# Kernel optimization log

Hardware: AMD Instinct MI355X
Metric: run time of the kernel (lower is better)

Reference implementation:

```python
import functools
import jax, jax.numpy as jnp
from jax import lax

D_MODEL = 1024
BATCH = 2
SEQ = 8192
DEPTH = 2
DEC_BATCH = 128
DEC_SEQ = 4
PAST_LEN = 16384

HEAD_DIM = 64
MIX_WIDTH = D_MODEL
MEM_HEADS = 4
MEM_WIDTH = MEM_HEADS * HEAD_DIM
MAIN_WIDTH = MIX_WIDTH - MEM_WIDTH
RWKV_HEADS = MAIN_WIDTH // HEAD_DIM
DECAY_LORA = 64
AAA_LORA = 64
GATE_LORA = 128
RWKV_COLS = 3 * MAIN_WIDTH + DECAY_LORA + AAA_LORA + GATE_LORA
A_IN_COLS = RWKV_COLS + MEM_WIDTH
SWA_Q_HEADS = MAIN_WIDTH // HEAD_DIM
SWA_KV_HEADS = 4
SWA_GROUP = SWA_Q_HEADS // SWA_KV_HEADS
KV_WIDTH = SWA_KV_HEADS * HEAD_DIM
WINDOW = 128
BLOCK = 128
N_MEM = 256
D_FF = 4 * D_MODEL
N_A = DEPTH // 2
N_B = DEPTH - N_A
ROPE_THETA = 10000.0
NORM_EPS = 1e-6
LNX_EPS = 6.4e-4
L2_EPS = 1e-12
ATTN_SCALE = HEAD_DIM ** -0.5


def rms_norm(x, g):
    xf = x.astype(jnp.float32)
    y = xf * lax.rsqrt(jnp.mean(xf * xf, axis=-1, keepdims=True) + NORM_EPS)
    return (y * g.astype(jnp.float32)).astype(x.dtype)


def rope(x, pos):
    half = HEAD_DIM // 2
    freqs = jnp.power(ROPE_THETA, -jnp.arange(half, dtype=jnp.float32) / half)
    ang = pos.astype(jnp.float32)[:, None] * freqs[None, :]
    cos, sin = jnp.cos(ang)[:, None, :], jnp.sin(ang)[:, None, :]
    xf = x.astype(jnp.float32)
    x1, x2 = xf[..., :half], xf[..., half:]
    return jnp.concatenate([x1 * cos - x2 * sin, x2 * cos + x1 * sin], axis=-1).astype(x.dtype)


def wkv_scan(r, w, k, v, a, b, S0):
    def step(S, inp):
        r_t, w_t, k_t, v_t, a_t, b_t = inp
        sa = jnp.einsum('bhij,bhj->bhi', S, a_t)
        S = S * w_t[:, :, None, :] + sa[..., None] * b_t[:, :, None, :] + v_t[..., None] * k_t[:, :, None, :]
        return S, jnp.einsum('bhij,bhj->bhi', S, r_t)
    xs = tuple(jnp.moveaxis(t, 1, 0) for t in (r, w, k, v, a, b))
    S, ys = lax.scan(step, S0, xs)
    return jnp.moveaxis(ys, 0, 1), S


def rwkv_time_mix(p, shift_prev, wkv_prev, mu, w_w2, w0, w_a2, a0, w_g2, k_k, k_a, r_k, lnx_w, lnx_b):
    B, T, _ = p.shape
    f32 = jnp.float32
    pf = p.astype(f32)
    prev = jnp.concatenate([shift_prev.astype(f32)[:, None], pf[:, :-1]], axis=1)
    ps = pf + (prev - pf) * mu.astype(f32)
    i1, i2, i3 = MAIN_WIDTH, 2 * MAIN_WIDTH, 3 * MAIN_WIDTH
    i4, i5 = i3 + DECAY_LORA, i3 + DECAY_LORA + AAA_LORA
    r, k, v, wd, ad, gd = jnp.split(ps, [i1, i2, i3, i4, i5], axis=-1)
    w_log = -jax.nn.softplus(-(w0.astype(f32) + jnp.tanh(wd) @ w_w2.astype(f32))) - 0.5
    decay = jnp.exp(-jnp.exp(w_log))
    a = jax.nn.sigmoid(a0.astype(f32) + ad @ w_a2.astype(f32))
    g = jax.nn.sigmoid(gd) @ w_g2.astype(f32)
    hs = lambda t: t.reshape(B, T, RWKV_HEADS, HEAD_DIM)
    kk = hs(k * k_k.astype(f32))
    kk = kk / jnp.maximum(jnp.linalg.norm(kk, axis=-1, keepdims=True), L2_EPS)
    k = k * (1.0 + (a - 1.0) * k_a.astype(f32))
    r_h, k_h, v_h, a_h = hs(r), hs(k), hs(v), hs(a)
    y, wkv = wkv_scan(r_h, hs(decay), k_h, v_h, -kk, kk * a_h, wkv_prev.astype(f32))
    mean = jnp.mean(y, axis=-1, keepdims=True)
    var = jnp.mean(jnp.square(y - mean), axis=-1, keepdims=True)
    y = ((y - mean) * lax.rsqrt(var + LNX_EPS)).reshape(B, T, MAIN_WIDTH) * lnx_w.astype(f32) + lnx_b.astype(f32)
    bonus = jnp.sum(r_h * k_h * r_k.astype(f32), axis=-1, keepdims=True) * v_h
    out = (y + bonus.reshape(B, T, MAIN_WIDTH)) * g
    return out.astype(p.dtype), p[:, -1], wkv.astype(wkv_prev.dtype)


def memory_kv(mem, g_norm, w_kv, g_knorm):
    B, M, _ = mem.shape
    kv = rms_norm(mem, g_norm) @ w_kv
    k = rms_norm(kv[..., :MEM_WIDTH].reshape(B, M, MEM_HEADS, HEAD_DIM), g_knorm)
    v = kv[..., MEM_WIDTH:].reshape(B, M, MEM_HEADS, HEAD_DIM)
    return k, v


def memory_attention(q, g_qnorm, mem_k, mem_v):
    B, T, _ = q.shape
    qh = rms_norm(q.reshape(B, T, MEM_HEADS, HEAD_DIM), g_qnorm)
    s = jnp.einsum('bthd,bmhd->bhtm', qh, mem_k, preferred_element_type=jnp.float32) * ATTN_SCALE
    p = jax.nn.softmax(s, axis=-1).astype(mem_v.dtype)
    return jnp.einsum('bhtm,bmhd->bthd', p, mem_v).reshape(B, T, MEM_WIDTH)


def sink_attention(q, k, v, mask, sinks):
    s = jnp.einsum('...qhgd,...khd->...hgqk', q, k, preferred_element_type=jnp.float32) * ATTN_SCALE
    s = jnp.where(mask[..., None, None, :, :], s, -jnp.inf)
    sink = sinks.astype(jnp.float32).reshape(SWA_KV_HEADS, SWA_GROUP, 1, 1)
    m = jnp.maximum(jnp.max(s, axis=-1, keepdims=True), sink)
    p = jnp.exp(s - m)
    p = p / (jnp.sum(p, axis=-1, keepdims=True) + jnp.exp(sink - m))
    return jnp.einsum('...hgqk,...khd->...qhgd', p.astype(v.dtype), v)


def swa_prompt_context(k, v):
    B, T = k.shape[:2]
    nb = T // BLOCK
    def band(t):
        tr = jnp.concatenate([jnp.zeros_like(t[:, :BLOCK]), t], axis=1)
        tr = tr.reshape(B, nb + 1, BLOCK, SWA_KV_HEADS, HEAD_DIM)
        return jnp.concatenate([tr[:, :-1], tr[:, 1:]], axis=2)
    kb, vb = band(k), band(v)
    blk = jnp.arange(nb)[:, None] * BLOCK
    qpos = blk + jnp.arange(BLOCK)[None, :]
    kpos = blk - BLOCK + jnp.arange(2 * BLOCK)[None, :]
    rel = qpos[:, :, None] - kpos[:, None, :]
    mask = (rel >= 0) & (rel < WINDOW) & (kpos[:, None, :] >= 0)
    def attend(q, sinks):
        qb = q.reshape(B, nb, BLOCK, SWA_KV_HEADS, SWA_GROUP, HEAD_DIM)
        return sink_attention(qb, kb, vb, mask, sinks).reshape(B, T, MAIN_WIDTH)
    win = min(WINDOW, T)
    return attend, k[:, T - win:], v[:, T - win:]


def swa_sample_context(k, v, k_buf, v_buf):
    B, T = k.shape[:2]
    W = k_buf.shape[1]
    kc = jnp.concatenate([k_buf.astype(k.dtype), k], axis=1)
    vc = jnp.concatenate([v_buf.astype(v.dtype), v], axis=1)
    qpos = PAST_LEN + jnp.arange(T)
    kpos = PAST_LEN - W + jnp.arange(W + T)
    rel = qpos[:, None] - kpos[None, :]
    mask = (rel >= 0) & (rel < WINDOW)
    def attend(q, sinks):
        qh = q.reshape(B, T, SWA_KV_HEADS, SWA_GROUP, HEAD_DIM)
        return sink_attention(qh, kc, vc, mask, sinks).reshape(B, T, MAIN_WIDTH)
    return attend, kc[:, T:], vc[:, T:]


def trunk(x, pos, mem_k, mem_v, shift0, wkv0, make_swa, *, norm_mix, norm_mlp, w_out, w_up, w_down,
          mem_qnorm, w_in_a, shift_mu, w_w2, w0, w_a2, a0, w_g2, k_k, k_a, r_k, lnx_w, lnx_b,
          w_in_b, swa_qnorm, sinks, kv_norm, w_kv, swa_knorm):
    B, T, _ = x.shape
    h = x
    new_shift, new_wkv = [], []
    attend = k_state = v_state = None
    for l in range(DEPTH):
        hn = rms_norm(h, norm_mix[l])
        if l < N_A:
            proj = hn @ w_in_a[l]
            main, sh, st = rwkv_time_mix(proj[..., :RWKV_COLS], shift0[l], wkv0[l], shift_mu[l], w_w2[l],
                                         w0[l], w_a2[l], a0[l], w_g2[l], k_k[l], k_a[l], r_k[l],
                                         lnx_w[l], lnx_b[l])
            new_shift.append(sh)
            new_wkv.append(st)
            q_mem = proj[..., RWKV_COLS:]
        else:
            j = l - N_A
            proj = hn @ w_in_b[j]
            q = rms_norm(proj[..., :MAIN_WIDTH].reshape(B, T, SWA_Q_HEADS, HEAD_DIM), swa_qnorm[j])
            main = attend(rope(q, pos), sinks[j])
            q_mem = proj[..., MAIN_WIDTH:]
        mem_o = memory_attention(q_mem, mem_qnorm[l], mem_k[l], mem_v[l])
        h = h + jnp.concatenate([main, mem_o], axis=-1) @ w_out[l]
        hn = rms_norm(h, norm_mlp[l])
        h = h + jnp.square(jax.nn.relu(hn @ w_up[l])) @ w_down[l]
        if l == N_A - 1:
            kv = rms_norm(h, kv_norm) @ w_kv
            k_sh = rope(rms_norm(kv[..., :KV_WIDTH].reshape(B, T, SWA_KV_HEADS, HEAD_DIM), swa_knorm), pos)
            v_sh = kv[..., KV_WIDTH:].reshape(B, T, SWA_KV_HEADS, HEAD_DIM)
            attend, k_state, v_state = make_swa(k_sh, v_sh)
    return h, jnp.stack(new_shift), jnp.stack(new_wkv), k_state, v_state


def setup_inputs(seed: int = 0) -> dict:
    key = jax.random.key(seed)
    ks = iter(jax.random.split(key, 48))
    def nrm(shape, scale=1.0):
        return jax.random.normal(next(ks), shape, jnp.float32) * scale
    def gain(shape):
        return 1.0 + nrm(shape, 0.05)
    def unif(shape, lo, hi):
        return jax.random.uniform(next(ks), shape, jnp.float32, lo, hi)
    win = min(WINDOW, PAST_LEN)
    return {
        "x_prompt": nrm((BATCH, SEQ, D_MODEL)),
        "x_sample": nrm((DEC_BATCH, DEC_SEQ, D_MODEL)),
        "state_rwkv_shift": nrm((N_A, DEC_BATCH, RWKV_COLS)),
        "state_rwkv_wkv": nrm((N_A, DEC_BATCH, RWKV_HEADS, HEAD_DIM, HEAD_DIM), 0.5),
        "cache_swa_k": nrm((DEC_BATCH, win, SWA_KV_HEADS, HEAD_DIM)),
        "cache_swa_v": nrm((DEC_BATCH, win, SWA_KV_HEADS, HEAD_DIM)),
        "cache_mem_k": nrm((DEPTH, DEC_BATCH, N_MEM, MEM_HEADS, HEAD_DIM)),
        "cache_mem_v": nrm((DEPTH, DEC_BATCH, N_MEM, MEM_HEADS, HEAD_DIM)),
        "mem_prompt": nrm((BATCH, N_MEM, D_MODEL)),
        "norm_mix": gain((DEPTH, D_MODEL)),
        "norm_mlp": gain((DEPTH, D_MODEL)),
        "w_out": nrm((DEPTH, MIX_WIDTH, D_MODEL), MIX_WIDTH ** -0.5),
        "w_up": nrm((DEPTH, D_MODEL, D_FF), D_MODEL ** -0.5),
        "w_down": nrm((DEPTH, D_FF, D_MODEL), D_FF ** -0.5),
        "mem_norm": gain((DEPTH, D_MODEL)),
        "w_mem_kv": nrm((DEPTH, D_MODEL, 2 * MEM_WIDTH), D_MODEL ** -0.5),
        "mem_qnorm": gain((DEPTH, HEAD_DIM)),
        "mem_knorm": gain((DEPTH, HEAD_DIM)),
        "w_in_a": nrm((N_A, D_MODEL, A_IN_COLS), D_MODEL ** -0.5),
        "shift_mu": unif((N_A, RWKV_COLS), 0.0, 1.0),
        "w_w2": nrm((N_A, DECAY_LORA, MAIN_WIDTH), 0.1),
        "w0": unif((N_A, MAIN_WIDTH), -6.5, -1.5),
        "w_a2": nrm((N_A, AAA_LORA, MAIN_WIDTH), AAA_LORA ** -0.5),
        "a0": nrm((N_A, MAIN_WIDTH), 0.1),
        "w_g2": nrm((N_A, GATE_LORA, MAIN_WIDTH), GATE_LORA ** -0.5),
        "k_k": 0.85 + nrm((N_A, MAIN_WIDTH), 0.05),
        "k_a": gain((N_A, MAIN_WIDTH)),
        "r_k": nrm((N_A, RWKV_HEADS, HEAD_DIM), 0.1),
        "lnx_w": gain((N_A, MAIN_WIDTH)),
        "lnx_b": nrm((N_A, MAIN_WIDTH), 0.02),
        "w_in_b": nrm((N_B, D_MODEL, MIX_WIDTH), D_MODEL ** -0.5),
        "swa_qnorm": gain((N_B, HEAD_DIM)),
        "sinks": nrm((N_B, SWA_Q_HEADS)),
# ... rest of the reference not shown
```

## Files before the change

kernel.hip:

```cpp
#include <hip/hip_runtime.h>
#include <cstdio>
#include <cstdint>
namespace pg8 {
#define PG8_LAS __attribute__((address_space(3)))
typedef unsigned short bf16_t;
typedef short bf16x8 __attribute__((ext_vector_type(8)));
typedef float f32x4 __attribute__((ext_vector_type(4)));
typedef unsigned u32x4 __attribute__((ext_vector_type(4)));
constexpr int BM = 256, BK = 64, HALF = 128, HTB = HALF * BK * 2  , STAGE_BYTES = 8 * HTB, NXCD = 8, WGM = 8;

__host__ __device__ __forceinline__ int lds_byte(int r, int c) { const int st = (r >> 4) * 2 + (c >> 5), rr = r & 15, cc = c & 31, ob = rr * 64 + cc * 2; return st * 1024 + (ob ^ (((ob >> 9) & 1) << 5)); }
__host__ __device__ __forceinline__ void stage_rc(int b, int& R, int& C) { const int st = b / 1024, sb = b % 1024, swz = sb ^ (((sb >> 9) & 1) << 5); R = (st >> 1) * 16 + swz / 64; C = (st & 1) * 32 + (swz % 64) / 2; }
__host__ __device__ __forceinline__ int perm32(int rho) { const int n = rho >> 4, i = rho & 15; return 8 * (i >> 2) + 4 * n + (i & 3); }

struct Unit { int pm, pn, kt0, nt; };
struct Gemm { const bf16_t* A; const bf16_t* Bt; int M, N, K; };

struct StaticOrder {
    int nM, nN, nwg, G, c, ntf;
    __host__ __device__ void init(int M, int N, int G_, int c_, int K_) { nM = M / BM; nN = N / BM; nwg = nM * nN; G = G_; c = c_; ntf = K_ / BK; }
    __host__ __device__ bool next(int i, Unit& u) const {
        const long L = (long)i * G + c; if (L >= nwg) return false;
        int wgid = (int)L; { const int q = nwg / NXCD, r = nwg % NXCD, xcd = wgid % NXCD, off = wgid / NXCD; wgid = (xcd < r ? xcd * (q + 1) : r * (q + 1) + (xcd - r) * q) + off; }
        const int nig = WGM * nN, gid = wgid / nig, fm = gid * WGM, gsz = (nM - fm) < WGM ? (nM - fm) : WGM;
// ... 7 lines not shown
    __host__ __device__ void init(int G_, int c_, int K_, int S_) { P.init(64 * BM, 4 * BM, G_, c_, K_); S = S_; ntf = K_ / BK; }
    __host__ __device__ bool next(int i, Unit& u) const {
        const long L = (long)i * P.G + P.c; if (L >= 256 + 8 * S) return false;
        const int Li = (int)L; const bool prm = Li < 256;
        const int w0 = prm ? Li : 0, wg = (w0 % NXCD) * (256 / NXCD) + w0 / NXCD, nig = WGM * 4, gid = wg / nig, fm = gid * WGM;
        const int pmP = fm + ((wg % nig) % WGM), pnP = (wg % nig) / WGM;
        const int Ls = prm ? 0 : Li - 256, tile = Ls / S, sl = Ls % S, nts = ntf / S;
        u.pm = prm ? pmP : 64 + (tile >> 2); u.pn = prm ? pnP : (tile & 3); u.nt = prm ? ntf : nts; u.kt0 = prm ? 0 : sl * nts; return true;
    }
    __device__ __forceinline__ void a_ready(const Unit&) const {}
    __device__ __forceinline__ void done(const Unit&) const {}
};


typedef float f32x2_t __attribute__((ext_vector_type(2))); typedef __bf16 bf16x2_t __attribute__((ext_vector_type(2)));
__device__ __forceinline__ unsigned cvt_pk_bf16(float lo, float hi) { f32x2_t v = {lo, hi}; bf16x2_t b = __builtin_convertvector(v, bf16x2_t); return __builtin_bit_cast(unsigned, b); }
__device__ __forceinline__ u32x4 pack8(f32x4 v0, f32x4 v1) { u32x4 w; w.x = cvt_pk_bf16(v0[0], v0[1]); w.y = cvt_pk_bf16(v0[2], v0[3]); w.z = cvt_pk_bf16(v1[0], v1[1]); w.w = cvt_pk_bf16(v1[2], v1[3]); return w; }

template <int M> __device__ __forceinline__ float swz_xor(float v) { return __int_as_float(__builtin_amdgcn_ds_swizzle(__float_as_int(v), (M << 10) | 0x1f)); }
__device__ __forceinline__ float add_x32(float v) { auto r = __builtin_amdgcn_permlane32_swap(__float_as_uint(v), __float_as_uint(v), false, false); return __uint_as_float(r[0]) + __uint_as_float(r[1]); }
__device__ __forceinline__ float max_x32(float v) { auto r = __builtin_amdgcn_permlane32_swap(__float_as_uint(v), __float_as_uint(v), false, false); return fmaxf(__uint_as_float(r[0]), __uint_as_float(r[1])); }
__device__ __forceinline__ float add_x16(float v) { return v + swz_xor<16>(v); }
template <int CTRL> __device__ __forceinline__ float dpp_mov(float v) { return __int_as_float(__builtin_amdgcn_update_dpp(0, __float_as_int(v), CTRL, 0xf, 0xf, false)); }
__device__ __forceinline__ float sum16_dpp(float v) { v += dpp_mov<0xB1>(v); v += dpp_mov<0x4E>(v); v += dpp_mov<0x141>(v); v += dpp_mov<0x140>(v); return v; }
__device__ __forceinline__ float max16_dpp(float v) { v = fmaxf(v, dpp_mov<0xB1>(v)); v = fmaxf(v, dpp_mov<0x4E>(v)); v = fmaxf(v, dpp_mov<0x141>(v)); v = fmaxf(v, dpp_mov<0x140>(v)); return v; }
__device__ __forceinline__ float sum4_dpp(float v) { v += dpp_mov<0xB1>(v); v += dpp_mov<0x4E>(v); return v; }
__device__ __forceinline__ float hsum4(f32x4 a) { return (a[0] + a[1]) + (a[2] + a[3]); }
__device__ __forceinline__ float row_rstd(const float* ssq, int row) {
    const f32x4* p = (const f32x4*)(ssq + (size_t)row * 16);
    const f32x4 a = p[0], b = p[1], c = p[2], d = p[3];
    const float s = (hsum4(a) + hsum4(b)) + (hsum4(c) + hsum4(d));
    return rsqrtf(s * (1.0f / 1024.0f) + 1e-6f);
}
template <int ACT> struct EpiScaleBf16 {
    static constexpr bool PERM = true, AFTER_DRAIN = false;
    bf16_t* O; int ldc; const float* ssq;
    __device__ __forceinline__ void operator()(const f32x4 (&acc)[2][2][4][2], const Unit& u, int wr, int wc, int fr_, int fq_) const {
        int fr = fr_, fq = fq_; asm volatile("" : "+v"(fr), "+v"(fq));
        const int row0 = u.pm * BM + wr * 64 + fr, col0 = u.pn * BM + wc * 32 + 8 * fq;
#pragma unroll
        for (int ai = 0; ai < 2; ++ai)
#pragma unroll
            for (int m = 0; m < 4; ++m) { const int row = row0 + ai * HALF + m * 16; const float rs = row_rstd(ssq, row); bf16_t* rowp = O + (size_t)row * ldc + col0;
#pragma unroll
                for (int bj = 0; bj < 2; ++bj) { f32x4 v0 = acc[ai][bj][m][0] * rs, v1 = acc[ai][bj][m][1] * rs;
                    if (ACT == 1) {
#pragma unroll
                        for (int e = 0; e < 4; ++e) { const float a = fmaxf(v0[e], 0.f), b = fmaxf(v1[e], 0.f); v0[e] = a * a; v1[e] = b * b; } }
                    *(u32x4*)(rowp + bj * HALF) = pack8(v0, v1); } }
    }
};
struct EpiResid {
    static constexpr bool PERM = true, AFTER_DRAIN = false;
    const float* base; const float* base2; int split; float* out; bf16_t* hb; float* ssq_out; float* slab; int S; int omask = -1;
    __device__ __forceinline__ void operator()(const f32x4 (&acc)[2][2][4][2], const Unit& u, int wr, int wc, int fr_, int fq_) const {
        int fr = fr_, fq = fq_; asm volatile("" : "+v"(fr), "+v"(fq));
        if (slab && u.pm >= 64) {
            float* sp = slab + ((size_t)((((u.pm - 64) << 2) + u.pn) * S + u.kt0 / u.nt) << 16) + (size_t)(wr * 64 + fr) * 256 + wc * 32 + 8 * fq;
#pragma unroll
            for (int ai = 0; ai < 2; ++ai)
#pragma unroll
                for (int m = 0; m < 4; ++m)
#pragma unroll
                    for (int bj = 0; bj < 2; ++bj) { float* p = sp + (size_t)(ai * HALF + m * 16) * 256 + bj * HALF; *(f32x4*)p = acc[ai][bj][m][0]; *(f32x4*)(p + 4) = acc[ai][bj][m][1]; }
            return;
        }
        const int row0 = u.pm * BM + wr * 64 + fr, col0 = u.pn * BM + wc * 32 + 8 * fq;
#pragma unroll
        for (int ai = 0; ai < 2; ++ai)
#pragma unroll
            for (int m = 0; m < 4; ++m) { const int row = row0 + ai * HALF + m * 16;
                const float* bp = (row < split ? base + (size_t)row * 1024 : base2 + (size_t)(row - split) * 1024) + col0;
                float* op = out + (size_t)(row & omask) * 1024 + col0; float ss = 0.f;
#pragma unroll
                for (int bj = 0; bj < 2; ++bj) { const f32x4 b0 = *(const f32x4*)(bp + bj * HALF), b1 = *(const f32x4*)(bp + bj * HALF + 4);
                    const f32x4 h0 = b0 + acc[ai][bj][m][0], h1 = b1 + acc[ai][bj][m][1];
                    *(f32x4*)(op + bj * HALF) = h0; *(f32x4*)(op + bj * HALF + 4) = h1;
                    if (hb) *(u32x4*)(hb + (size_t)row * 1024 + col0 + bj * HALF) = pack8(h0, h1);
                    ss += hsum4(h0 * h0) + hsum4(h1 * h1); }
                if (ssq_out) { ss = add_x16(ss); ss = add_x32(ss); if (fq == 0) ssq_out[(size_t)row * 16 + u.pn * 4 + wc] = ss; }
                if (m & 1) asm volatile("" ::: "memory"); }
    }
};
template <class Epi, class Sched, bool ALIGN_EPI = false, bool SP2 = false>
__device__ __forceinline__ void gemm_phase(PG8_LAS unsigned char* lds, const Gemm g, const Sched& S, const Epi& E, int wid_in, int lane_in) {
    const int wid = wid_in, lane = lane_in, tid = wid * 64 + lane, wr = wid >> 2, wc = wid & 3, fr = lane & 15, fq = lane >> 4;
    const int K = g.K;
    unsigned voffA[2], voffB[2];
#pragma unroll
    for (int i = 0; i < 2; ++i) { int R, C; stage_rc(tid * 16 + i * 8192, R, C); const int Rb = Epi::PERM ? ((R & ~31) + perm32(R & 31)) : R;
        voffA[i] = (unsigned)(R * K + C) * 2u; voffB[i] = (unsigned)(Rb * K + C) * 2u; }
    const size_t kstep = (size_t)(BK * 2);
    const size_t hstep = (size_t)HALF * K * 2;
    const size_t tstep = 2 * hstep;
    const unsigned ldsw = (unsigned)wid * 1024u;
    const int aoff = lds_byte(wr * 64 + fr, fq * 8), boff = lds_byte(wc * 32 + fr, fq * 8);
#define PG8_SA(b, h) (((b) * 2 + (h)) * HTB)
#define PG8_SB(b, h) ((4 + (b) * 2 + (h)) * HTB)
#define PG8_STAGE(bufoff, gbase, voff) do { _Pragma("unroll") for (int _i = 0; _i < 2; ++_i) \
        __builtin_amdgcn_global_load_lds((const unsigned*)((const char*)(gbase) + (voff)[_i]), (PG8_LAS unsigned*)(lds + (bufoff) + ldsw + _i * 8192), 16, 0, 0); } while (0)
#define PG8_LDA(dst, b, h) do { _Pragma("unroll") for (int m = 0; m < 4; ++m) _Pragma("unroll") for (int k = 0; k < 2; ++k) dst[m][k] = *(const PG8_LAS bf16x8*)(lds + PG8_SA(b, h) + aoff + m * 2048 + k * 1024); } while (0)
#define PG8_LDB(dst, b, h) do { _Pragma("unroll") for (int n = 0; n < 2; ++n) _Pragma("unroll") for (int k = 0; k < 2; ++k) dst[n][k] = *(const PG8_LAS bf16x8*)(lds + PG8_SB(b, h) + boff + n * 2048 + k * 1024); } while (0)
#define PG8_MMA(ai, bj, At, Bt) do { __builtin_amdgcn_s_setprio(1); _Pragma("unroll") for (int m = 0; m < 4; ++m) _Pragma("unroll") for (int n = 0; n < 2; ++n) _Pragma("unroll") for (int k = 0; k < 2; ++k) \
        acc[ai][bj][m][n] = __builtin_amdgcn_mfma_f32_16x16x32_bf16(Bt[n][k], At[m][k], acc[ai][bj][m][n], 0, 0, 0); __builtin_amdgcn_s_setprio(0); } while (0)
#define PG8_WAIT_V(n) asm volatile("s_waitcnt vmcnt(" #n ")" ::: "memory")
#define PG8_WAIT_L(n) asm volatile("s_waitcnt lgkmcnt(" #n ")" ::: "memory")
#define PG8_BAR __builtin_amdgcn_s_barrier()
#define PG8_SCHED __builtin_amdgcn_sched_barrier(0)
    Unit cur, nxt; int ui = 0;
    if (!S.next(0, cur)) return;
    f32x4 acc[2][2][4][2];
#pragma unroll
    for (int a = 0; a < 2; ++a)
#pragma unroll
        for (int b = 0; b < 2; ++b)
#pragma unroll
            for (int m = 0; m < 4; ++m)
#pragma unroll
                for (int n = 0; n < 2; ++n) acc[a][b][m][n] = (f32x4){0.f, 0.f, 0.f, 0.f};
    bf16x8 At[4][2], B0[2][2], B1[2][2];
    const char* cA = (const char*)g.A + (size_t)cur.pm * tstep + (size_t)cur.kt0 * kstep; const char* cB = (const char*)g.Bt + (size_t)cur.pn * tstep + (size_t)cur.kt0 * kstep;
    S.a_ready(cur);
    if constexpr (SP2) {
        PG8_STAGE(PG8_SB(0, 0), cB, voffB); PG8_STAGE(PG8_SB(0, 1), cB + hstep, voffB); PG8_STAGE(PG8_SA(0, 0), cA, voffA); PG8_STAGE(PG8_SA(0, 1), cA + hstep, voffA);
        if (wr == 1) PG8_BAR;
        PG8_WAIT_V(2); PG8_BAR;
        PG8_STAGE(PG8_SB(1, 0), cB + kstep, voffB); PG8_STAGE(PG8_SA(1, 0), cA + kstep, voffA); PG8_STAGE(PG8_SB(1, 1), cB + hstep + kstep, voffB);
        PG8_WAIT_V(6); PG8_BAR;
    } else {
        PG8_STAGE(PG8_SB(0, 0), cB, voffB); PG8_STAGE(PG8_SA(0, 0), cA, voffA); PG8_STAGE(PG8_SB(0, 1), cB + hstep, voffB); PG8_STAGE(PG8_SA(0, 1), cA + hstep, voffA);
// ... 348 lines not shown
    const int c = lane & 7;
    int nbase = row_off + n0; if (sig) { const int ng = row_off + n0; nbase = (ng & ~255) + wsig_inv(ng & 255); }
#pragma unroll
    for (int j = 0; j < 4; ++j) { const int n = (lane >> 3) + 8 * j; const LAS float* s = scr + (8 * c) * 33 + n;
        v4u o; o.x = cvt_pk_bf16(s[0 * 33], s[1 * 33]); o.y = cvt_pk_bf16(s[2 * 33], s[3 * 33]); o.z = cvt_pk_bf16(s[4 * 33], s[5 * 33]); o.w = cvt_pk_bf16(s[6 * 33], s[7 * 33]);
        *(GAS v4u*)(WT + (size_t)(nbase + n) * K + k0 + 8 * c) = o; }
    LDS_WAIT(); asm volatile("" ::: "memory");
}
__device__ __forceinline__ void row_to_bf16_ssq(const float* xrow, bf16* orow, float* ssqrow, int lane) {
    const GAS f32x4* xr = (const GAS f32x4*)xrow + lane;
    f32x4 v[4]; float s = 0.f;
#pragma unroll
    for (int j = 0; j < 4; ++j) { v[j] = xr[64 * j]; s += (v[j].x * v[j].x + v[j].y * v[j].y) + (v[j].z * v[j].z + v[j].w * v[j].w); }
    s = wave_sum(s);
    GAS v2u* o8 = (GAS v2u*)orow + lane;
#pragma unroll
    for (int j = 0; j < 4; ++j) o8[64 * j] = pack4(v[j]);
    if (lane < 16) ssqrow[lane] = lane == 0 ? s : 0.f;
}
__device__ __forceinline__ void p0_prologue(Frame& F) {
    LAS float* scr = (LAS float*)(F.lds + RING_OFF + F.wave * 16384);
    const int gw = F.vcu * NWAVES + F.wave, NGW = F.G * NWAVES;
    unsigned char* ws = F.ws;
    int it = gw;
#define P0_JOB(Wp, K_, N_, WTp, roff, sg, gn) { const int ni = ((K_) / 64) * ((N_) / 32); for (; it < ni; it += NGW) p0_transpose_item((Wp), (K_), (N_), (WTp), (roff), (sg), (gn), scr, it, F.lane); it -= ni; }
    P0_JOB(F.in[I_WINA], DM, NCOLA, (bf16*)(ws + WS_WA), 0, false, F.in[I_NMIX]);
    P0_JOB(F.in[I_WOUT], DM, DM, (bf16*)(ws + WS_WOUT), 0, false, nullptr);
    P0_JOB(F.in[I_WOUT] + (size_t)DM * DM, DM, DM, (bf16*)(ws + WS_WOUT) + (size_t)DM * DM, 0, false, nullptr);
    P0_JOB(F.in[I_WUP], DM, FF, (bf16*)(ws + WS_WUP), 0, false, F.in[I_NMLP]);
    P0_JOB(F.in[I_WUP] + (size_t)DM * FF, DM, FF, (bf16*)(ws + WS_WUP) + (size_t)DM * FF, 0, false, F.in[I_NMLP] + DM);
    P0_JOB(F.in[I_WDN], FF, DM, (bf16*)(ws + WS_WDN), 0, false, nullptr);
    P0_JOB(F.in[I_WDN] + (size_t)DM * FF, FF, DM, (bf16*)(ws + WS_WDN) + (size_t)DM * FF, 0, false, nullptr);
    P0_JOB(F.in[I_WINB], DM, DM, (bf16*)(ws + WS_WB), 0, true, F.in[I_NMIX] + DM);
    P0_JOB(F.in[I_WKV], DM, 512, (bf16*)(ws + WS_WB), 1024, true, F.in[I_KVN]);
    P0_JOB(F.in[I_WMKV], DM, 512, (bf16*)(ws + WS_WM), 0, true, F.in[I_MNORM]);
    P0_JOB(F.in[I_WMKV] + (size_t)DM * 512, DM, 512, (bf16*)(ws + WS_WM), 512, true, F.in[I_MNORM] + DM);
    P0_JOB(F.in[I_WW2], 64, 768, (bf16*)(ws + WS_WW2), 0, false, nullptr);
    P0_JOB(F.in[I_WA2], 64, 768, (bf16*)(ws + WS_WA2), 0, false, nullptr);
    P0_JOB(F.in[I_WG2], 128, 768, (bf16*)(ws + WS_WG2), 0, false, nullptr);
#undef P0_JOB
    for (int m = gw; m < R; m += NGW) { const float* xr = m < RP ? F.in[I_XP] + (size_t)m * DM : F.in[I_XS] + (size_t)(m - RP) * DM;
        row_to_bf16_ssq(xr, (bf16*)(ws + WS_HB) + (size_t)m * DM, (float*)(ws + WS_SSQ) + (size_t)m * 16, F.lane); }
    for (int m = gw; m < 512; m += NGW) row_to_bf16_ssq(F.in[I_MEMP] + (size_t)m * DM, (bf16*)(ws + WS_MB) + (size_t)m * DM, (float*)(ws + WS_SSQM) + (size_t)m * 16, F.lane);
    { const int gt = F.vcu * NWAVES * 64 + F.tid, NGT = F.G * NWAVES * 64; float* rt = (float*)(ws + WS_ROPE);
      for (int i = gt; i < 8196 * 32; i += NGT) { const int p = i >> 5, f = i & 31; const float pos = (float)(p < 8192 ? p : 16384 + (p - 8192));
          double fq_ = 1.0; for (int k = 0; k < f; ++k) fq_ *= 0.74989420933245582730; const float ang = pos * (float)fq_; const double rev = (double)ang * 0.15915494309189535; const float fr = (float)(rev - floor(rev));
          rt[2 * i] = __builtin_amdgcn_cosf(fr); rt[2 * i + 1] = __builtin_amdgcn_sinf(fr); } }
    { const int gt = F.vcu * NWAVES * 64 + F.tid, NGT = F.G * NWAVES * 64; const int per = 124 * 256 / 4;
      for (int i = gt; i < SB * per; i += NGT) { const int b = i / per, r = i % per;
          ((GAS f32x4*)(F.out + O_SSK + (size_t)b * 128 * 256))[r] = ((const GAS f32x4*)(F.in[I_CSK] + (size_t)b * 128 * 256 + 4 * 256))[r];
          ((GAS f32x4*)(F.out + O_SSV + (size_t)b * 128 * 256))[r] = ((const GAS f32x4*)(F.in[I_CSV] + (size_t)b * 128 * 256 + 4 * 256))[r]; } }
}

__device__ __forceinline__ void finalize_sample(Frame& F, const float* base  , int S, bool want_hb) {
    const int gw = F.vcu * NWAVES + F.wave, NGW = F.G * NWAVES; const float* slab = (const float*)(F.ws + WS_SLAB);
    for (int rs = gw; rs < RS; rs += NGW) { const int row = RP + rs, tile0 = (rs >> 8) << 2, r = rs & 255; float ss = 0.f;
#pragma unroll
        for (int pn = 0; pn < 4; ++pn) { f32x4 h = *(const GAS f32x4*)(base + (size_t)rs * DM + pn * 256 + 4 * F.lane);
            for (int s = 0; s < S; ++s) h += *(const GAS f32x4*)(slab + ((size_t)((tile0 + pn) * S + s) << 16) + r * 256 + 4 * F.lane);
            *(GAS f32x4*)(F.out + O_Y + (size_t)row * DM + pn * 256 + 4 * F.lane) = h;
            if (want_hb) *(GAS v2u*)((bf16*)(F.ws + WS_HB) + (size_t)row * DM + pn * 256 + 4 * F.lane) = pack4(h);
            ss += (h[0] * h[0] + h[1] * h[1]) + (h[2] * h[2] + h[3] * h[3]); }
        if (want_hb) { ss = wave_sum(ss); if (F.lane < 16) ((float*)(F.ws + WS_SSQ))[(size_t)row * 16 + F.lane] = F.lane == 0 ? ss : 0.f; } }
}

constexpr int LSTR = 144, SLOT = 64 * LSTR;
__device__ __forceinline__ int rec_index(int chunk, int h) { return ((chunk >> 7) * NH + h) * 128 + (chunk & 127); }
constexpr int REC_PT = 0, REC_QS = 8192, REC_RY = 16384, REC_YL = 24576, REC_BV = 32768;
__device__ __forceinline__ bf16x8 lfrag(const LAS unsigned char* m, int row, int k) { return *(const LAS bf16x8*)(m + row * LSTR + k * 2); }
__device__ __forceinline__ void mm_strip(f32x4 (&acc)[4], const LAS unsigned char* X, const LAS unsigned char* Y, int w, int c, int g) {
#pragma unroll
    for (int ks = 0; ks < 2; ++ks) { const bf16x8 a = lfrag(X, 16 * w + c, 32 * ks + 8 * g);
#pragma unroll
        for (int n = 0; n < 4; ++n) acc[n] = mfma16(a, lfrag(Y, 16 * n + c, 32 * ks + 8 * g), acc[n]); }
}
__device__ __forceinline__ void mm_strip2(f32x4 (&acc0)[4], f32x4 (&acc1)[4], const LAS unsigned char* X, const LAS unsigned char* Y0, const LAS unsigned char* Y1, int w, int c, int g) {
#pragma unroll
    for (int ks = 0; ks < 2; ++ks) { const bf16x8 a = lfrag(X, 16 * w + c, 32 * ks + 8 * g);
#pragma unroll
        for (int n = 0; n < 4; ++n) { acc0[n] = mfma16(a, lfrag(Y0, 16 * n + c, 32 * ks + 8 * g), acc0[n]); acc1[n] = mfma16(a, lfrag(Y1, 16 * n + c, 32 * ks + 8 * g), acc1[n]); } }
}
__device__ __forceinline__ void zero4(f32x4 (&a)[4]) {
#pragma unroll
    for (int n = 0; n < 4; ++n) a[n] = (f32x4){0.f, 0.f, 0.f, 0.f};
}
__device__ __forceinline__ void st_T(LAS unsigned char* dest, const f32x4 (&acc)[4], int w, int c, int g) {
#pragma unroll
    for (int n = 0; n < 4; ++n) *(LAS v2u*)(dest + (16 * n + c) * LSTR + (16 * w + 4 * g) * 2) = pack4(acc[n]);
}
__device__ __forceinline__ void st_T_global(unsigned char* dest  , const f32x4 (&acc)[4], int w, int c, int g) {
#pragma unroll
    for (int n = 0; n < 4; ++n) *(GAS v2u*)(dest + (16 * n + c) * 128 + (16 * w + 4 * g) * 2) = pack4(acc[n]);
}
__device__ __forceinline__ void load_shift8(const bf16* cur, const bf16* prv, const float* mu, float (&o)[8]) {
    const v4u cw = *(const GAS v4u*)cur; v4u pw = {0u, 0u, 0u, 0u}; if (prv) pw = *(const GAS v4u*)prv;
    const f32x4 m0 = *(const GAS f32x4*)mu, m1 = *(const GAS f32x4*)(mu + 4);
    const float cf[8] = {bflo(cw.x), bfhi(cw.x), bflo(cw.y), bfhi(cw.y), bflo(cw.z), bfhi(cw.z), bflo(cw.w), bfhi(cw.w)};
    const float pf[8] = {bflo(pw.x), bfhi(pw.x), bflo(pw.y), bfhi(pw.y), bflo(pw.z), bfhi(pw.z), bflo(pw.w), bfhi(pw.w)};
    const float mf[8] = {m0[0], m0[1], m0[2], m0[3], m1[0], m1[1], m1[2], m1[3]};
#pragma unroll
    for (int i = 0; i < 8; ++i) o[i] = cf[i] + (pf[i] - cf[i]) * mf[i];
}
__device__ __forceinline__ bf16x8 pack_frag(const float (&v)[8]) {
    v4u w; w.x = cvt_pk_bf16(v[0], v[1]); w.y = cvt_pk_bf16(v[2], v[3]); w.z = cvt_pk_bf16(v[4], v[5]); w.w = cvt_pk_bf16(v[6], v[7]); return __builtin_bit_cast(bf16x8, w);
}

struct PrepPf { v4u raw[3][2]; v4u prv; v4u lc[2][2], lp[2][2]; };
__device__ __forceinline__ void prep_issue(Frame& F, int unit, PrepPf& pf) {
    const int th = (F.wave & 3) * 64 + F.lane; const int chunk = unit / NH, h = unit % NH, row0 = chunk * 64; const bool first = (chunk & 127) == 0;
    const bf16* proj = (const bf16*)(F.ws + WS_PROJ);
#pragma unroll
    for (int a = 0; a < 3; ++a)
#pragma unroll
        for (int i = 0; i < 2; ++i) { const int id = th + 256 * i; pf.raw[a][i] = *(const GAS v4u*)(proj + (size_t)(row0 + (id >> 3)) * NCOLA + a * 768 + h * 64 + (id & 7) * 8); }
    pf.prv = (v4u){0u, 0u, 0u, 0u};
    if (th < 24 && !first) pf.prv = *(const GAS v4u*)(proj + (size_t)(row0 - 1) * NCOLA + (th >> 3) * 768 + h * 64 + (th & 7) * 8);
// ... 466 lines not shown
    __syncthreads();
    const int lo = args.ph_lo, hi = args.ph_hi;
    XcdBarrier bar; bar.wave0 = F.wave == 0; bar.bar = (unsigned*)(F.ctl + CW_BAR); bar.x = 0; bar.st = nullptr;
    bar = xcd_barrier_post((unsigned*)(F.ctl + CW_BAR), (volatile LAS unsigned*)(F.lds + MISC_OFF) + 8, F.wave == 0);
#define IN(k) (((PM >> (k)) & 1) && lo <= (k) && (k) < hi)
#ifndef MK_DUP
#define MK_DUP -1
#endif
#define PH_REP(k) ((MK_DUP == (k)) ? 2 : 1)
#define SEAM(k) do { if (IN(k) && IN((k) + 1)) xcd_barrier(bar); } while (0)
    const int gw = F.vcu * NWAVES + F.wave, NGW = F.G * NWAVES;
#define SSQ ((float*)(F.ws + WS_SSQ))
#define HB ((bf16*)(F.ws + WS_HB))
#define MIX ((bf16*)(F.ws + WS_MIX))
#define HH ((bf16*)(F.ws + WS_H))
#define PHASE_BEGIN() do { int z_ = 0; unsigned char* ws_ = args.ws; float* out_ = args.out; asm volatile("" : "+s"(z_), "+s"(ws_), "+s"(out_)); F.in = args.in + z_; F.ws = ws_; F.out = out_; \
                           F.lane = mk_lane(); F.tid = F.wave * 64 + F.lane; } while (0)

    if (IN(0)) for (int rep_ = 0; rep_ < PH_REP(0); ++rep_) { PHASE_BEGIN(); p0_prologue(F); } SEAM(0);

    if (IN(1)) for (int rep_ = 0; rep_ < PH_REP(1); ++rep_) { PHASE_BEGIN();
        { pg8::Gemm g{HB, (const bf16*)(F.ws + WS_WA), R, NCOLA, DM}; pg8::StaticOrder S; S.init(R, NCOLA, F.G, (int)blockIdx.x, DM);
          pg8::EpiScaleBf16<0> E{(bf16*)(F.ws + WS_PROJ), NCOLA, SSQ};
          pg8::gemm_phase<pg8::EpiScaleBf16<0>, pg8::StaticOrder, true, true>(F.lds + RING_OFF, g, S, E, F.wave, F.lane); }
#ifndef NO_MEMKV
        { pg8::Gemm g{(const bf16*)(F.ws + WS_MB), (const bf16*)(F.ws + WS_WM), 512, 1024, DM}; pg8::StaticOrder S; S.init(512, 1024, F.G, (int)blockIdx.x, DM);
          pg8::EpiMemKV E{F.ws, F.out, F.in[I_MKN]};
          pg8::gemm_phase<pg8::EpiMemKV, pg8::StaticOrder, true, true>(F.lds + RING_OFF, g, S, E, F.wave, F.lane); }
#endif
    } SEAM(1);

    if (IN(2)) for (int rep_ = 0; rep_ < ((MK_DUP == 2 || (MK_DUP >= 20 && MK_DUP < 30)) ? 2 : 1); ++rep_) { PHASE_BEGIN();
        const int half = F.wave >> 2; const int gw = F.vcu * NWAVES + F.wave, NGW = F.G * NWAVES;
        LAS unsigned char* hb = F.lds + half * PREP_HALF; LAS float* wtot = (LAS float*)(F.lds + WTOT_OFF + half * 1024);
        const int slim = (rep_ == 1 && MK_DUP == 21) ? 3 : (rep_ == 1 && MK_DUP == 22) ? 5 : 99;
        if (!(rep_ == 1 && MK_DUP == 20)) { LAS unsigned char* prow = F.lds + WTOT_OFF + 2048 + half * 512; PrepPf pf; if (F.vcu < NUNIT / 2) prep_issue(F, 2 * F.vcu + half, pf);
            for (int pi = F.vcu; pi < NUNIT / 2; pi += F.G) rwkv_prep_unit(F, 2 * pi + half, hb, wtot, prow, pf, pi + F.G < NUNIT / 2, 2 * (pi + F.G) + half, slim); }
        if (!(rep_ == 1 && (MK_DUP == 21 || MK_DUP == 22))) for (int t = gw; t < SB * NH + 2; t += NGW) {
            if (t < SB * NH) rwkv_sample_task(F, t);
            else { const int b = t - SB * NH; const bf16* lr = (const bf16*)(F.ws + WS_PROJ) + (size_t)(b * T + T - 1) * NCOLA; float* o = F.out + O_PSHIFT + (size_t)b * RWKV_COLS;
                for (int q = F.lane; q < RWKV_COLS; q += 64) o[q] = bf2f(lr[q]); } }
    } SEAM(2);

    if (IN(3)) for (int rep_ = 0; rep_ < ((MK_DUP == 30 || MK_DUP == 31) ? 2 : 1); ++rep_) { PHASE_BEGIN();
        const int nscan = NB * NH * 4;
        if (F.vcu < nscan) { if (F.wave == 0 && (rep_ == 0 || MK_DUP == 31)) rwkv_scan_chain(F, F.vcu >> 2, F.vcu & 3); }
        else if (rep_ == 0 || MK_DUP == 30) { const int ow = (F.vcu - nscan) * NWAVES + F.wave, NOW = (F.G - nscan) * NWAVES; LAS float* wl = (LAS float*)(F.lds + F.wave * 12288);
            for (int t = ow; t < 2048 + 512; t += NOW) { if (t < 2048) memattn_prompt_task(F, 0, t); else memattn_sample_task(F, 0, t - 2048, wl); } }
    } SEAM(3);

    if (IN(4)) for (int rep_ = 0; rep_ < PH_REP(4); ++rep_) { PHASE_BEGIN(); for (int it = gw; it < NUNIT * 4; it += NGW) rwkv_yout_item(F, it); } SEAM(4);

    if (IN(5)) for (int rep_ = 0; rep_ < PH_REP(5); ++rep_) { PHASE_BEGIN(); pg8::Gemm g{MIX, (const bf16*)(F.ws + WS_WOUT), R, DM, DM}; pg8::TailOrder S; S.init(F.G, (int)blockIdx.x, DM, S_K1);
        pg8::EpiResid E{F.in[I_XP], F.in[I_XS], RP, F.out + O_Y, HB, SSQ, (float*)(F.ws + WS_SLAB), S_K1};
        pg8::gemm_phase<pg8::EpiResid, pg8::TailOrder, true, true>(F.lds + RING_OFF, g, S, E, F.wave, F.lane); } SEAM(5);
    if (IN(6)) for (int rep_ = 0; rep_ < PH_REP(6); ++rep_) { PHASE_BEGIN(); finalize_sample(F, F.in[I_XS], S_K1, true); xcd_barrier(bar);
        pg8::Gemm g{HB, (const bf16*)(F.ws + WS_WUP), R, FF, DM}; pg8::StaticOrder S; S.init(R, FF, F.G, (int)blockIdx.x, DM);
        pg8::EpiScaleBf16<1> E{HH, FF, SSQ};
        pg8::gemm_phase<pg8::EpiScaleBf16<1>, pg8::StaticOrder, true, true>(F.lds + RING_OFF, g, S, E, F.wave, F.lane); } SEAM(6);
    if (IN(7)) for (int rep_ = 0; rep_ < PH_REP(7); ++rep_) { PHASE_BEGIN(); pg8::Gemm g{HH, (const bf16*)(F.ws + WS_WDN), R, DM, FF}; pg8::TailOrder S; S.init(F.G, (int)blockIdx.x, FF, S_K4);
        pg8::EpiResid E{F.out + O_Y, F.out + O_Y + (size_t)RP * DM, RP, rep_ == 0 ? F.out + O_Y : (float*)(F.ws + WS_PROJ), rep_ == 0 ? HB : nullptr, rep_ == 0 ? SSQ : nullptr, (float*)(F.ws + WS_SLAB), S_K4, rep_ == 0 ? -1 : 255};
        pg8::gemm_phase<pg8::EpiResid, pg8::TailOrder, true, true>(F.lds + RING_OFF, g, S, E, F.wave, F.lane); } SEAM(7);

    if (IN(8)) for (int rep_ = 0; rep_ < PH_REP(8); ++rep_) { PHASE_BEGIN(); finalize_sample(F, F.out + O_Y + (size_t)RP * DM, S_K4, true); xcd_barrier(bar);
        pg8::Gemm g{HB, (const bf16*)(F.ws + WS_WB), R, NCOLB, DM}; pg8::StaticOrder S; S.init(R, NCOLB, F.G, (int)blockIdx.x, DM);
        pg8::EpiL1 E{F.ws, F.out, F.in[I_QN], F.in[I_MQN] + 64, F.in[I_KN]};
        pg8::gemm_phase<pg8::EpiL1, pg8::StaticOrder, true, true>(F.lds + RING_OFF, g, S, E, F.wave, F.lane); } SEAM(8);

    if (IN(9)) for (int rep_ = 0; rep_ < PH_REP(9); ++rep_) { PHASE_BEGIN(); LAS float* wl = (LAS float*)(F.lds + F.wave * 12288);
        for (int t = gw; t < 6144 + 2048 + 512 + 512; t += NGW) {
            if (t < 6144) swa_prompt_task(F, t); else if (t < 8192) memattn_prompt_task(F, 1, t - 6144);
            else if (t < 8704) swa_sample_task(F, t - 8192, wl); else memattn_sample_task(F, 1, t - 8704, wl); }
    } SEAM(9);

    if (IN(10)) for (int rep_ = 0; rep_ < PH_REP(10); ++rep_) { PHASE_BEGIN(); pg8::Gemm g{MIX, (const bf16*)(F.ws + WS_WOUT) + (size_t)DM * DM, R, DM, DM}; pg8::TailOrder S; S.init(F.G, (int)blockIdx.x, DM, S_K1);
        pg8::EpiResid E{F.out + O_Y, F.out + O_Y + (size_t)RP * DM, RP, F.out + O_Y, HB, SSQ, (float*)(F.ws + WS_SLAB), S_K1};
        pg8::gemm_phase<pg8::EpiResid, pg8::TailOrder, true, true>(F.lds + RING_OFF, g, S, E, F.wave, F.lane); } SEAM(10);
    if (IN(11)) for (int rep_ = 0; rep_ < PH_REP(11); ++rep_) { PHASE_BEGIN(); finalize_sample(F, F.out + O_Y + (size_t)RP * DM, S_K1, true); xcd_barrier(bar);
        pg8::Gemm g{HB, (const bf16*)(F.ws + WS_WUP) + (size_t)DM * FF, R, FF, DM}; pg8::StaticOrder S; S.init(R, FF, F.G, (int)blockIdx.x, DM);
        pg8::EpiScaleBf16<1> E{HH, FF, SSQ};
        pg8::gemm_phase<pg8::EpiScaleBf16<1>, pg8::StaticOrder, true, true>(F.lds + RING_OFF, g, S, E, F.wave, F.lane); } SEAM(11);
    if (IN(12)) for (int rep_ = 0; rep_ < PH_REP(12); ++rep_) { PHASE_BEGIN(); pg8::Gemm g{HH, (const bf16*)(F.ws + WS_WDN) + (size_t)DM * FF, R, DM, FF}; pg8::TailOrder S; S.init(F.G, (int)blockIdx.x, FF, S_K4);
        pg8::EpiResid E{F.out + O_Y, F.out + O_Y + (size_t)RP * DM, RP, F.out + O_Y, nullptr, nullptr, (float*)(F.ws + WS_SLAB), S_K4};
        pg8::gemm_phase<pg8::EpiResid, pg8::TailOrder, true, true>(F.lds + RING_OFF, g, S, E, F.wave, F.lane);
        xcd_barrier(bar); finalize_sample(F, F.out + O_Y + (size_t)RP * DM, S_K4, false); }
#undef IN
#undef SEAM
#undef SSQ
#undef HB
#undef MIX
#undef HH
#undef PHASE_BEGIN
}

template <int PM> static void launch_pm(int grid, hipStream_t stream, const Args& a) { hipLaunchKernelGGL(yoco_fwd<PM>, dim3(grid), dim3(NWAVES * 64), LDS_BYTES, stream, a); }
template <int PM> static bool set_lds() { return hipFuncSetAttribute((const void*)yoco_fwd<PM>, hipFuncAttributeMaxDynamicSharedMemorySize, LDS_BYTES) == hipSuccess; }
extern "C" void kernel_launch(void* const* d_in, const int* in_sizes, int n_in, void* d_out, int out_size, void* d_ws, size_t ws_size, hipStream_t stream) {
    static int grid = 0;
    if (grid == 0) {
        if (n_in != N_IN || (size_t)out_size != O_END || ws_size < WS_END) { fprintf(stderr, "kernel_launch: unexpected shapes (n_in %d, out %d, ws %zu < %zu)\n", n_in, out_size, ws_size, (size_t)WS_END); grid = -1; return; }
        int dev = 0, cus = 0;
        if (hipGetDevice(&dev) != hipSuccess || hipDeviceGetAttribute(&cus, hipDeviceAttributeMultiprocessorCount, dev) != hipSuccess) { grid = -1; return; }
        bool ok = true;
#if MK_ONE_LAUNCH
        ok = set_lds<0x1fff>();
#else
        ok = set_lds<1>() && set_lds<2>() && set_lds<4>() && set_lds<8>() && set_lds<16>() && set_lds<32>() && set_lds<64>() && set_lds<128>() && set_lds<256>() && set_lds<512>() && set_lds<1024>() && set_lds<2048>() && set_lds<4096>();
#endif
        if (!ok) { grid = -1; return; }
        (void)hipGetLastError();
        grid = cus;
    }
    if (grid < 0) return;
    (void)hipMemsetAsync((char*)d_ws + WS_CTL, 0, CTL_ZERO_BYTES, stream);
    Args a{};
    for (int i = 0; i < N_IN; ++i) a.in[i] = (const float*)d_in[i];
    a.out = (float*)d_out; a.ws = (unsigned char*)d_ws;
#if MK_ONE_LAUNCH
    a.ph_lo = 0; a.ph_hi = N_PHASES; launch_pm<0x1fff>(grid, stream, a);
#else
#define LP(p) a.ph_lo = (p); a.ph_hi = (p) + 1; launch_pm<(1 << (p))>(grid, stream, a);
    LP(0) LP(1) LP(2) LP(3) LP(4) LP(5) LP(6) LP(7) LP(8) LP(9) LP(10) LP(11) LP(12)
#undef LP
#endif
}
```

Measured before the change: 1.562 ms.

## Carry residual stream in bf16 between layers instead of fp32 round-trips

The residual-add epilogues now read the residual base from the bf16 hidden buffer and stop writing the fp32 residual to the output tensor for intermediate phases. Only the final down-projection writes fp32 output. The sample-side finalize path follows the same scheme. This removes fp32 read and write traffic on the residual stream. In exchange the residual is rounded to bf16 at every sublayer, which lowers accuracy.

```diff
diff --git a/kernel.hip b/kernel.hip
--- a/kernel.hip
+++ b/kernel.hip
@@ -83,7 +83,7 @@
 };
 struct EpiResid {
     static constexpr bool PERM = true, AFTER_DRAIN = false;
-    const float* base; const float* base2; int split; float* out; bf16_t* hb; float* ssq_out; float* slab; int S; int omask = -1;
+    const float* base; const float* base2; int split; float* out; bf16_t* hb; float* ssq_out; float* slab; int S; const bf16_t* hbase = nullptr; int omask = -1;
     __device__ __forceinline__ void operator()(const f32x4 (&acc)[2][2][4][2], const Unit& u, int wr, int wc, int fr_, int fq_) const {
         int fr = fr_, fq = fq_; asm volatile("" : "+v"(fr), "+v"(fq));
         if (slab && u.pm >= 64) {
@@ -102,11 +102,15 @@
 #pragma unroll
             for (int m = 0; m < 4; ++m) { const int row = row0 + ai * HALF + m * 16;
                 const float* bp = (row < split ? base + (size_t)row * 1024 : base2 + (size_t)(row - split) * 1024) + col0;
-                float* op = out + (size_t)(row & omask) * 1024 + col0; float ss = 0.f;
-#pragma unroll
-                for (int bj = 0; bj < 2; ++bj) { const f32x4 b0 = *(const f32x4*)(bp + bj * HALF), b1 = *(const f32x4*)(bp + bj * HALF + 4);
+                float ss = 0.f;
+#pragma unroll
+                for (int bj = 0; bj < 2; ++bj) { f32x4 b0, b1;
+                    if (hbase) { const u32x4 w = *(const u32x4*)(hbase + (size_t)row * 1024 + col0 + bj * HALF);
+                        b0 = (f32x4){__uint_as_float(w.x << 16), __uint_as_float(w.x & 0xffff0000u), __uint_as_float(w.y << 16), __uint_as_float(w.y & 0xffff0000u)};
+                        b1 = (f32x4){__uint_as_float(w.z << 16), __uint_as_float(w.z & 0xffff0000u), __uint_as_float(w.w << 16), __uint_as_float(w.w & 0xffff0000u)}; }
+                    else { b0 = *(const f32x4*)(bp + bj * HALF); b1 = *(const f32x4*)(bp + bj * HALF + 4); }
                     const f32x4 h0 = b0 + acc[ai][bj][m][0], h1 = b1 + acc[ai][bj][m][1];
-                    *(f32x4*)(op + bj * HALF) = h0; *(f32x4*)(op + bj * HALF + 4) = h1;
+                    if (out) { float* op = out + (size_t)(row & omask) * 1024 + col0; *(f32x4*)(op + bj * HALF) = h0; *(f32x4*)(op + bj * HALF + 4) = h1; }
                     if (hb) *(u32x4*)(hb + (size_t)row * 1024 + col0 + bj * HALF) = pack8(h0, h1);
                     ss += hsum4(h0 * h0) + hsum4(h1 * h1); }
                 if (ssq_out) { ss = add_x16(ss); ss = add_x32(ss); if (fq == 0) ssq_out[(size_t)row * 16 + u.pn * 4 + wc] = ss; }
@@ -561,16 +565,18 @@
           ((GAS f32x4*)(F.out + O_SSV + (size_t)b * 128 * 256))[r] = ((const GAS f32x4*)(F.in[I_CSV] + (size_t)b * 128 * 256 + 4 * 256))[r]; } }
 }
 
-__device__ __forceinline__ void finalize_sample(Frame& F, const float* base  , int S, bool want_hb) {
+__device__ __forceinline__ void finalize_sample(Frame& F, const float* fbase  , int S, bool last) {
     const int gw = F.vcu * NWAVES + F.wave, NGW = F.G * NWAVES; const float* slab = (const float*)(F.ws + WS_SLAB);
     for (int rs = gw; rs < RS; rs += NGW) { const int row = RP + rs, tile0 = (rs >> 8) << 2, r = rs & 255; float ss = 0.f;
 #pragma unroll
-        for (int pn = 0; pn < 4; ++pn) { f32x4 h = *(const GAS f32x4*)(base + (size_t)rs * DM + pn * 256 + 4 * F.lane);
+        for (int pn = 0; pn < 4; ++pn) { f32x4 h;
+            if (fbase) h = *(const GAS f32x4*)(fbase + (size_t)rs * DM + pn * 256 + 4 * F.lane);
+            else h = unpack4(*(const GAS v2u*)((const bf16*)(F.ws + WS_HB) + (size_t)row * DM + pn * 256 + 4 * F.lane));
             for (int s = 0; s < S; ++s) h += *(const GAS f32x4*)(slab + ((size_t)((tile0 + pn) * S + s) << 16) + r * 256 + 4 * F.lane);
-            *(GAS f32x4*)(F.out + O_Y + (size_t)row * DM + pn * 256 + 4 * F.lane) = h;
-            if (want_hb) *(GAS v2u*)((bf16*)(F.ws + WS_HB) + (size_t)row * DM + pn * 256 + 4 * F.lane) = pack4(h);
+            if (last) *(GAS f32x4*)(F.out + O_Y + (size_t)row * DM + pn * 256 + 4 * F.lane) = h;
+            else *(GAS v2u*)((bf16*)(F.ws + WS_HB) + (size_t)row * DM + pn * 256 + 4 * F.lane) = pack4(h);
             ss += (h[0] * h[0] + h[1] * h[1]) + (h[2] * h[2] + h[3] * h[3]); }
-        if (want_hb) { ss = wave_sum(ss); if (F.lane < 16) ((float*)(F.ws + WS_SSQ))[(size_t)row * 16 + F.lane] = F.lane == 0 ? ss : 0.f; } }
+        if (!last) { ss = wave_sum(ss); if (F.lane < 16) ((float*)(F.ws + WS_SSQ))[(size_t)row * 16 + F.lane] = F.lane == 0 ? ss : 0.f; } }
 }
 
 constexpr int LSTR = 144, SLOT = 64 * LSTR;
@@ -1143,17 +1149,17 @@
     if (IN(4)) for (int rep_ = 0; rep_ < PH_REP(4); ++rep_) { PHASE_BEGIN(); for (int it = gw; it < NUNIT * 4; it += NGW) rwkv_yout_item(F, it); } SEAM(4);
 
     if (IN(5)) for (int rep_ = 0; rep_ < PH_REP(5); ++rep_) { PHASE_BEGIN(); pg8::Gemm g{MIX, (const bf16*)(F.ws + WS_WOUT), R, DM, DM}; pg8::TailOrder S; S.init(F.G, (int)blockIdx.x, DM, S_K1);
-        pg8::EpiResid E{F.in[I_XP], F.in[I_XS], RP, F.out + O_Y, HB, SSQ, (float*)(F.ws + WS_SLAB), S_K1};
+        pg8::EpiResid E{F.in[I_XP], F.in[I_XS], RP, nullptr, HB, SSQ, (float*)(F.ws + WS_SLAB), S_K1};
         pg8::gemm_phase<pg8::EpiResid, pg8::TailOrder, true, true>(F.lds + RING_OFF, g, S, E, F.wave, F.lane); } SEAM(5);
-    if (IN(6)) for (int rep_ = 0; rep_ < PH_REP(6); ++rep_) { PHASE_BEGIN(); finalize_sample(F, F.in[I_XS], S_K1, true); xcd_barrier(bar);
+    if (IN(6)) for (int rep_ = 0; rep_ < PH_REP(6); ++rep_) { PHASE_BEGIN(); finalize_sample(F, F.in[I_XS], S_K1, false); xcd_barrier(bar);
         pg8::Gemm g{HB, (const bf16*)(F.ws + WS_WUP), R, FF, DM}; pg8::StaticOrder S; S.init(R, FF, F.G, (int)blockIdx.x, DM);
         pg8::EpiScaleBf16<1> E{HH, FF, SSQ};
         pg8::gemm_phase<pg8::EpiScaleBf16<1>, pg8::StaticOrder, true, true>(F.lds + RING_OFF, g, S, E, F.wave, F.lane); } SEAM(6);
-    if (IN(7)) for (int rep_ = 0; rep_ < PH_REP(7); ++rep_) { PHASE_BEGIN(); pg8::Gemm g{HH, (const bf16*)(F.ws + WS_WDN), R, DM, FF}; pg8::TailOrder S; S.init(F.G, (int)blockIdx.x, FF, S_K4);
-        pg8::EpiResid E{F.out + O_Y, F.out + O_Y + (size_t)RP * DM, RP, rep_ == 0 ? F.out + O_Y : (float*)(F.ws + WS_PROJ), rep_ == 0 ? HB : nullptr, rep_ == 0 ? SSQ : nullptr, (float*)(F.ws + WS_SLAB), S_K4, rep_ == 0 ? -1 : 255};
+    if (IN(7)) { PHASE_BEGIN(); pg8::Gemm g{HH, (const bf16*)(F.ws + WS_WDN), R, DM, FF}; pg8::TailOrder S; S.init(F.G, (int)blockIdx.x, FF, S_K4);
+        pg8::EpiResid E{nullptr, nullptr, RP, nullptr, HB, SSQ, (float*)(F.ws + WS_SLAB), S_K4, HB};
         pg8::gemm_phase<pg8::EpiResid, pg8::TailOrder, true, true>(F.lds + RING_OFF, g, S, E, F.wave, F.lane); } SEAM(7);
 
-    if (IN(8)) for (int rep_ = 0; rep_ < PH_REP(8); ++rep_) { PHASE_BEGIN(); finalize_sample(F, F.out + O_Y + (size_t)RP * DM, S_K4, true); xcd_barrier(bar);
+    if (IN(8)) for (int rep_ = 0; rep_ < PH_REP(8); ++rep_) { PHASE_BEGIN(); finalize_sample(F, nullptr, S_K4, false); xcd_barrier(bar);
         pg8::Gemm g{HB, (const bf16*)(F.ws + WS_WB), R, NCOLB, DM}; pg8::StaticOrder S; S.init(R, NCOLB, F.G, (int)blockIdx.x, DM);
         pg8::EpiL1 E{F.ws, F.out, F.in[I_QN], F.in[I_MQN] + 64, F.in[I_KN]};
         pg8::gemm_phase<pg8::EpiL1, pg8::StaticOrder, true, true>(F.lds + RING_OFF, g, S, E, F.wave, F.lane); } SEAM(8);
@@ -1165,16 +1171,16 @@
     } SEAM(9);
 
     if (IN(10)) for (int rep_ = 0; rep_ < PH_REP(10); ++rep_) { PHASE_BEGIN(); pg8::Gemm g{MIX, (const bf16*)(F.ws + WS_WOUT) + (size_t)DM * DM, R, DM, DM}; pg8::TailOrder S; S.init(F.G, (int)blockIdx.x, DM, S_K1);
-        pg8::EpiResid E{F.out + O_Y, F.out + O_Y + (size_t)RP * DM, RP, F.out + O_Y, HB, SSQ, (float*)(F.ws + WS_SLAB), S_K1};
+        pg8::EpiResid E{nullptr, nullptr, RP, nullptr, HB, SSQ, (float*)(F.ws + WS_SLAB), S_K1, HB};
         pg8::gemm_phase<pg8::EpiResid, pg8::TailOrder, true, true>(F.lds + RING_OFF, g, S, E, F.wave, F.lane); } SEAM(10);
-    if (IN(11)) for (int rep_ = 0; rep_ < PH_REP(11); ++rep_) { PHASE_BEGIN(); finalize_sample(F, F.out + O_Y + (size_t)RP * DM, S_K1, true); xcd_barrier(bar);
+    if (IN(11)) for (int rep_ = 0; rep_ < PH_REP(11); ++rep_) { PHASE_BEGIN(); finalize_sample(F, nullptr, S_K1, false); xcd_barrier(bar);
         pg8::Gemm g{HB, (const bf16*)(F.ws + WS_WUP) + (size_t)DM * FF, R, FF, DM}; pg8::StaticOrder S; S.init(R, FF, F.G, (int)blockIdx.x, DM);
         pg8::EpiScaleBf16<1> E{HH, FF, SSQ};
         pg8::gemm_phase<pg8::EpiScaleBf16<1>, pg8::StaticOrder, true, true>(F.lds + RING_OFF, g, S, E, F.wave, F.lane); } SEAM(11);
     if (IN(12)) for (int rep_ = 0; rep_ < PH_REP(12); ++rep_) { PHASE_BEGIN(); pg8::Gemm g{HH, (const bf16*)(F.ws + WS_WDN) + (size_t)DM * FF, R, DM, FF}; pg8::TailOrder S; S.init(F.G, (int)blockIdx.x, FF, S_K4);
-        pg8::EpiResid E{F.out + O_Y, F.out + O_Y + (size_t)RP * DM, RP, F.out + O_Y, nullptr, nullptr, (float*)(F.ws + WS_SLAB), S_K4};
+        pg8::EpiResid E{nullptr, nullptr, RP, F.out + O_Y, nullptr, nullptr, (float*)(F.ws + WS_SLAB), S_K4, HB};
         pg8::gemm_phase<pg8::EpiResid, pg8::TailOrder, true, true>(F.lds + RING_OFF, g, S, E, F.wave, F.lane);
-        xcd_barrier(bar); finalize_sample(F, F.out + O_Y + (size_t)RP * DM, S_K4, false); }
+        xcd_barrier(bar); finalize_sample(F, nullptr, S_K4, true); }
 #undef IN
 #undef SEAM
 #undef SSQ
```

Measured after the change: 1.493 ms. -4.4%, faster.
